# Performance work log

Hardware: AMD Instinct MI355X
Metric: run time of the kernel (lower is better)

Reference implementation:

```python
"""One inference step of a 1-layer hybrid streaming encoder (parallel head groups).

Each layer: adaLN-modulated RMSNorm -> ONE combined input projection whose columns
are partitioned into
  group A (chunked gMLP spatial gating, 4 channel groups x 128): u | v | SiLU gate
  group B (HGRN2, 4 heads, key/state dim 128, value dim 128): q | f | i | SiLU gate
-> per-group token mixing -> concat(A, B) -> ONE output projection -> adaLN-gated residual.
Final adaLN-modulated RMSNorm.

Inputs:
  x_prompt (BATCH, SEQ, D_MODEL), x_sample (DEC_BATCH, DEC_SEQ, D_MODEL)
  c_prompt (BATCH, D_MODEL), c_sample (DEC_BATCH, D_MODEL)
  state_hgrn (DEPTH, DEC_BATCH, B_HEADS, B_KEY_DIM, B_VAL_DIM): carried HGRN2 state
  weights (see setup_inputs)
Returns the tuple
  (y_prompt        (BATCH, SEQ, D_MODEL),
   y_sample        (DEC_BATCH, DEC_SEQ, D_MODEL),
   state_hgrn_prompt (DEPTH, BATCH, B_HEADS, B_KEY_DIM, B_VAL_DIM),
   state_hgrn_sample (DEPTH, DEC_BATCH, B_HEADS, B_KEY_DIM, B_VAL_DIM),
   state_gmlp_v_sample (DEPTH, DEC_BATCH, DEC_SEQ, A_WIDTH))
The gMLP group takes no state input: its 128-position chunks are aligned so the
sample frames (positions PAST_LEN..) open a new chunk; their normalised v rows are
returned as the state the rest of that chunk will need.
"""
import jax, jax.numpy as jnp
from jax import lax

D_MODEL = 1024
BATCH = 32
SEQ = 2048
DEPTH = 1
DEC_BATCH = 16
DEC_SEQ = 16

CHUNK = 64
D_MIX = D_MODEL
A_WIDTH = D_MIX // 2
B_WIDTH = D_MIX - A_WIDTH
GMLP_CHUNK = 128
A_GROUPS = 4
A_GROUP_DIM = A_WIDTH // A_GROUPS
B_HEADS = 4
B_KEY_DIM = B_WIDTH // B_HEADS
B_VAL_DIM = B_WIDTH // B_HEADS
B_FDIM = B_HEADS * B_KEY_DIM
HGRN_BLOCK = 32
EPS = 1e-6
IN_WIDTH = 3 * A_WIDTH + 2 * B_FDIM + 2 * B_WIDTH


def rmsnorm(x, g):
    xf = x.astype(jnp.float32)
    y = xf * lax.rsqrt(jnp.mean(xf * xf, axis=-1, keepdims=True) + EPS)
    return (y * g).astype(x.dtype)


def layernorm(x, g, b):
    xf = x.astype(jnp.float32)
    mu = jnp.mean(xf, axis=-1, keepdims=True)
    var = jnp.mean(jnp.square(xf - mu), axis=-1, keepdims=True)
    return ((xf - mu) * lax.rsqrt(var + EPS) * g + b).astype(x.dtype)


def hgrn2_chunkwise(q, k, v, log_f, S0, block):
    Bsz, T, H, DK = q.shape
    DV = v.shape[-1]
    N = T // block
    r = lambda t: t.reshape(Bsz, N, block, H, t.shape[-1])
    q, k, v, log_f = r(q), r(k), r(v), r(log_f)
    b = jnp.cumsum(log_f, axis=2)
    b_last = b[:, :, -1]
    q_dec = q * jnp.exp(b)
    k_inv = k * jnp.exp(-b)
    k_end = k * jnp.exp(b_last[:, :, None] - b)
    causal = jnp.tril(jnp.ones((block, block), dtype=bool))
    att = jnp.einsum('bnthd,bnshd->bnhts', q_dec, k_inv)
    att = jnp.where(causal, att, 0.0)
    o_intra = jnp.einsum('bnhts,bnshv->bnthv', att, v)
    dS = jnp.einsum('bnshd,bnshv->nbhdv', k_end, v)
    decay = jnp.moveaxis(jnp.exp(b_last), 1, 0)

    def step(S, inp):
        dec, ds = inp
        return dec[..., None] * S + ds, S

    S_fin, S_start = lax.scan(step, S0, (decay, dS))
    o_inter = jnp.einsum('bnthd,nbhdv->bnthv', q_dec, S_start)
    o = (o_intra + o_inter).reshape(Bsz, T, H, DV)
    return o, S_fin


def mixer_layer(x, c, S0, lb, norm_g, w_ada, b_ada, w_in, ln_v_g, ln_v_b, w_sp, b_sp,
                gnorm_g, w_out):
    Bsz, L, _ = x.shape
    mod = jax.nn.silu(c) @ w_ada + b_ada
    shift, scale, gate = jnp.split(mod, 3, axis=-1)
    h = rmsnorm(x, norm_g) * (1.0 + scale[:, None]) + shift[:, None]
    z = h @ w_in
    o1 = A_WIDTH; o2 = o1 + A_WIDTH; o3 = o2 + A_WIDTH
    o4 = o3 + B_FDIM; o5 = o4 + B_FDIM; o6 = o5 + B_WIDTH
    u, v, ga = z[..., :o1], z[..., o1:o2], z[..., o2:o3]
    qb, fb, ib, gb = z[..., o3:o4], z[..., o4:o5], z[..., o5:o6], z[..., o6:]

    v = layernorm(v, ln_v_g, ln_v_b)
    P = min(L, GMLP_CHUNK)
    N = L // P
    pos = jnp.arange(P)
    mask = (pos[None, :] // CHUNK) <= (pos[:, None] // CHUNK)
    Wm = jnp.where(mask[None], w_sp[:, :P, :P], 0.0)
    vr = v.reshape(Bsz, N, P, A_GROUPS, A_GROUP_DIM)
    sp = jnp.einsum('gij,bnjgc->bnigc', Wm, vr) + jnp.transpose(b_sp[:, :P])[None, None, :, :, None]
    a_out = u * sp.reshape(Bsz, L, A_WIDTH).astype(u.dtype) * jax.nn.silu(ga)

    qf = jax.nn.silu(qb.astype(jnp.float32)).reshape(Bsz, L, B_HEADS, B_KEY_DIM)
    fg = lb + (1.0 - lb) * jax.nn.sigmoid(fb.astype(jnp.float32))
    kf = (1.0 - fg).reshape(Bsz, L, B_HEADS, B_KEY_DIM)
    log_f = jnp.log(fg).reshape(Bsz, L, B_HEADS, B_KEY_DIM)
    vf = ib.astype(jnp.float32).reshape(Bsz, L, B_HEADS, B_VAL_DIM)
    block = HGRN_BLOCK if L % HGRN_BLOCK == 0 else L
    o, S_fin = hgrn2_chunkwise(qf, kf, log_f, vf, S0, block) if False else hgrn2_chunkwise(qf, kf, vf, log_f, S0, block)
    o = rmsnorm(o, gnorm_g.reshape(B_HEADS, B_VAL_DIM)).reshape(Bsz, L, B_WIDTH)
    b_out = o.astype(x.dtype) * jax.nn.silu(gb)

    out = jnp.concatenate([a_out, b_out], axis=-1) @ w_out
    x = x + gate[:, None] * out
    return x, S_fin, v


def setup_inputs(seed: int = 0) -> dict:
    key = jax.random.key(seed)
    ks = jax.random.split(key, 20)
    f32 = jnp.float32
    nrm = lambda k, s: jax.random.normal(k, s, f32)
    return {
        'x_prompt': nrm(ks[0], (BATCH, SEQ, D_MODEL)),
        'x_sample': nrm(ks[1], (DEC_BATCH, DEC_SEQ, D_MODEL)),
        'c_prompt': nrm(ks[2], (BATCH, D_MODEL)),
        'c_sample': nrm(ks[3], (DEC_BATCH, D_MODEL)),
        'state_hgrn': 0.5 * nrm(ks[4], (DEPTH, DEC_BATCH, B_HEADS, B_KEY_DIM, B_VAL_DIM)),
        'norm_g': 1.0 + 0.02 * nrm(ks[5], (DEPTH, D_MODEL)),
        'w_ada': 0.5 * D_MODEL ** -0.5 * nrm(ks[6], (DEPTH, D_MODEL, 3 * D_MODEL)),
        'b_ada': 0.02 * nrm(ks[7], (DEPTH, 3 * D_MODEL)),
        'w_in': D_MODEL ** -0.5 * nrm(ks[8], (DEPTH, D_MODEL, IN_WIDTH)),
        'ln_v_g': 1.0 + 0.02 * nrm(ks[9], (DEPTH, A_WIDTH)),
        'ln_v_b': 0.02 * nrm(ks[10], (DEPTH, A_WIDTH)),
        'w_sp': GMLP_CHUNK ** -0.5 * nrm(ks[11], (DEPTH, A_GROUPS, GMLP_CHUNK, GMLP_CHUNK)),
        'b_sp': 1.0 + 0.1 * nrm(ks[12], (DEPTH, A_GROUPS, GMLP_CHUNK)),
        'lb_logits': 0.1 * nrm(ks[13], (DEPTH + 1, B_FDIM)),
        'gnorm_g': 1.0 + 0.02 * nrm(ks[14], (DEPTH, B_WIDTH)),
        'w_out': D_MIX ** -0.5 * nrm(ks[15], (DEPTH, D_MIX, D_MODEL)),
        'g_final': 1.0 + 0.02 * nrm(ks[16], (D_MODEL,)),
        'w_ada_f': 0.5 * D_MODEL ** -0.5 * nrm(ks[17], (D_MODEL, 2 * D_MODEL)),
        'b_ada_f': 0.02 * nrm(ks[18], (2 * D_MODEL,)),
    }


def final_norm(x, c, g_final, w_ada_f, b_ada_f):
    mod = jax.nn.silu(c) @ w_ada_f + b_ada_f
    shift, scale = jnp.split(mod, 2, axis=-1)
    return rmsnorm(x, g_final) * (1.0 + scale[:, None]) + shift[:, None]


def reference(x_prompt, x_sample, c_prompt, c_sample, state_hgrn, norm_g, w_ada, b_ada,
              w_in, ln_v_g, ln_v_b, w_sp, b_sp, lb_logits, gnorm_g, w_out, g_final,
              w_ada_f, b_ada_f):
    lower = jnp.cumsum(jax.nn.softmax(lb_logits.astype(jnp.float32), axis=0), axis=0)
    xp, xs = x_prompt, x_sample
    Sp_list, Ss_list, vs_list = [], [], []
    for l in range(DEPTH):
        S0p = jnp.zeros((xp.shape[0], B_HEADS, B_KEY_DIM, B_VAL_DIM), jnp.float32)
        xp, Sp, _ = mixer_layer(xp, c_prompt, S0p, lower[l], norm_g[l], w_ada[l], b_ada[l],
                                w_in[l], ln_v_g[l], ln_v_b[l], w_sp[l], b_sp[l],
                                gnorm_g[l], w_out[l])
        xs, Ss, vs = mixer_layer(xs, c_sample, state_hgrn[l].astype(jnp.float32), lower[l],
                                 norm_g[l], w_ada[l], b_ada[l], w_in[l], ln_v_g[l],
                                 ln_v_b[l], w_sp[l], b_sp[l], gnorm_g[l], w_out[l])
        Sp_list.append(Sp)
        Ss_list.append(Ss)
        vs_list.append(vs)
    y_prompt = final_norm(xp, c_prompt, g_final, w_ada_f, b_ada_f)
    y_sample = final_norm(xs, c_sample, g_final, w_ada_f, b_ada_f)
    state_hgrn_prompt = jnp.stack(Sp_list)
    state_hgrn_sample = jnp.stack(Ss_list)
    state_gmlp_v_sample = jnp.stack(vs_list)
    return (y_prompt, y_sample, state_hgrn_prompt, state_hgrn_sample, state_gmlp_v_sample)
```

## Files before the change

kernel.hip:

```cpp
#include <hip/hip_runtime.h>
#include <hip/hip_cooperative_groups.h>
#include <cstdio>
namespace cg = cooperative_groups;

#define LAS __attribute__((address_space(3)))
#define DI __device__ __forceinline__
#define RMAP(r) ((size_t)((((r) >> 4) * bstr) + ((((r) & 7) << 1) | (((r) >> 3) & 1))))
typedef unsigned short bf16_t;
typedef short bf16x8 __attribute__((ext_vector_type(8)));
typedef short s16x4 __attribute__((ext_vector_type(4)));
typedef float f32x4 __attribute__((ext_vector_type(4)));
typedef float f32x2 __attribute__((ext_vector_type(2)));
typedef float f32x16 __attribute__((ext_vector_type(16)));
typedef unsigned u32x4 __attribute__((ext_vector_type(4)));
typedef unsigned u32x2 __attribute__((ext_vector_type(2)));
typedef __bf16 bf2_t __attribute__((ext_vector_type(2)));
typedef _Float16 h2_t __attribute__((ext_vector_type(2)));

constexpr int DM = 1024, SEQ = 2048, MP = 32 * 2048, MS = 256, MT = MP + MS, INW = 3584;
constexpr float EPS = 1e-6f;
constexpr int NTHREADS = 512;

constexpr size_t SZ_ROWS1024_BF = (size_t)MT * 1024 * 2;
constexpr size_t SZ_ROWS512_BF = (size_t)MT * 512 * 2;
constexpr size_t WS_HB = 0;
constexpr size_t WS_WINT = WS_HB + SZ_ROWS1024_BF;
constexpr size_t WS_WOUTT = WS_WINT + (size_t)INW * 1024 * 2;
constexpr size_t WS_MOD = WS_WOUTT + (size_t)1024 * 1024 * 2;
constexpr size_t WS_ROWSS = WS_MOD + (size_t)48 * 5120 * 4;
constexpr size_t WS_WM = WS_ROWSS + (size_t)MT * 4;
constexpr size_t WS_ZB = WS_WM + (size_t)4 * 128 * 128 * 2;
constexpr size_t WS_ZF = WS_ZB + 6 * SZ_ROWS512_BF;
constexpr size_t WS_MIX = WS_ZF + (size_t)MT * 512 * 2;
constexpr size_t WS_XNEW = WS_MIX + SZ_ROWS1024_BF;
constexpr size_t WS_BAR = WS_XNEW + SZ_ROWS1024_BF;
constexpr size_t WS_BAR_BYTES = 16384;
constexpr size_t WS_CTR = WS_BAR + 15360;
constexpr size_t WS_END = WS_BAR + WS_BAR_BYTES;

constexpr int LDS_BYTES = 144 * 1024;

struct Params {
    const float* x_prompt; const float* x_sample; const float* c_prompt; const float* c_sample; const float* state_in;
    const float* norm_g; const float* w_ada; const float* b_ada; const float* w_in; const float* ln_v_g; const float* ln_v_b;
    const float* w_sp; const float* b_sp; const float* lb_logits; const float* gnorm_g; const float* w_out; const float* g_final;
    const float* w_ada_f; const float* b_ada_f;
    float* y_prompt; float* y_sample; float* st_prompt; float* st_sample; float* v_sample;
    bf16_t* hb; bf16_t* winT; bf16_t* woutT; float* mod; float* rowss; bf16_t* wm;
    bf16_t* zu; bf16_t* zv; bf16_t* zga; bf16_t* zq; bf16_t* zi; bf16_t* zgb; unsigned short* zf;
    bf16_t* mix; bf16_t* xnew; unsigned* ctr; unsigned* bar;
    int ph_lo, ph_hi;
};

DI unsigned pk2(float lo, float hi) { f32x2 v = {lo, hi}; bf2_t r = __builtin_convertvector(v, bf2_t); return __builtin_bit_cast(unsigned, r); }
DI unsigned pkh2(float lo, float hi) { f32x2 v = {lo, hi}; h2_t r = __builtin_convertvector(v, h2_t); return __builtin_bit_cast(unsigned, r); }
DI f32x2 unpkh2(unsigned u) { return __builtin_convertvector(__builtin_bit_cast(h2_t, u), f32x2); }
DI float bflo(unsigned u) { return __uint_as_float(u << 16); }
DI float bfhi(unsigned u) { return __uint_as_float(u & 0xffff0000u); }
DI float bf1(bf16_t u) { return __uint_as_float(((unsigned)u) << 16); }
// ... 283 lines not shown
    __syncthreads();
    if (kh == 1) *(LAS f32x4*)(lds + (mt * 64 + lane) * 16) = acc;
    __syncthreads();
    if (kh == 0) { acc += *(const LAS f32x4*)(lds + (mt * 64 + lane) * 16);
        u32x2 w; w.x = pk2(acc[0], acc[1]); w.y = pk2(acc[2], acc[3]);
        *(u32x2*)(ob + ((size_t)MP + rb * 64 + mt * 16 + l16) * 1024 + cb * 16 + 4 * kg) = w; }
}

DI void p0_transpose_tile(const float* __restrict__ W, int ldw, bf16_t* __restrict__ Wt, int k0, int n0, int nsrc, LAS float* tile) {
    const int tid = threadIdx.x;
    { const int nn = tid & 63, kg = tid >> 6;
#pragma unroll
      for (int i = 0; i < 8; ++i) { const int kk = kg * 8 + i; tile[kk * 65 + nn] = W[(size_t)(k0 + kk) * ldw + nsrc + nn]; } }
    __syncthreads();
    { const int kp = tid & 31, ng = tid >> 5;
#pragma unroll
      for (int i = 0; i < 4; ++i) { const int nn = ng * 4 + i; const unsigned w = pk2(tile[(2 * kp) * 65 + nn], tile[(2 * kp + 1) * 65 + nn]);
          *(unsigned*)(Wt + (size_t)(n0 + nn) * 1024 + k0 + 2 * kp) = w; } }
    __syncthreads();
}

DI void p0_mod_item(int it, const Params& P, LAS float* sm) {
    const int tid = threadIdx.x, cg = tid & 7, rg = (tid >> 3) & 3, kq = tid >> 5;
    const int j0 = it * 32; const float* W; int ldw; const float* bias; int jc;
    if (j0 < 3072) { W = P.w_ada; ldw = 3072; bias = P.b_ada; jc = j0; } else { W = P.w_ada_f; ldw = 2048; bias = P.b_ada_f; jc = j0 - 3072; }
    f32x4 acc[12];
#pragma unroll
    for (int r = 0; r < 12; ++r) acc[r] = (f32x4){0.f, 0.f, 0.f, 0.f};
#pragma unroll 1
    for (int pass = 0; pass < 2; ++pass) {
        const float* Wp = W + (size_t)(pass * 512 + kq * 32) * ldw + jc + cg * 4;
        f32x4 wc[8];
#pragma unroll
        for (int kk = 0; kk < 8; ++kk) wc[kk] = *(const f32x4*)(Wp + (size_t)kk * ldw);
        __syncthreads();
        for (int e = tid; e < 48 * 512; e += NTHREADS) { const int r = e >> 9, kk = e & 511;
            const float x = (r < 32) ? P.c_prompt[r * 1024 + pass * 512 + kk] : P.c_sample[(r - 32) * 1024 + pass * 512 + kk];
            sm[kk * 52 + r] = silu_f(x); }
        __syncthreads();
#pragma unroll 1
        for (int bt = 0; bt < 4; ++bt) {
            f32x4 wn[8];
            const int nb = (bt + 1 < 4) ? bt + 1 : 3;
#pragma unroll
            for (int kk = 0; kk < 8; ++kk) wn[kk] = *(const f32x4*)(Wp + (size_t)(nb * 8 + kk) * ldw);
#pragma unroll
            for (int kk = 0; kk < 8; ++kk) { const int k = kq * 32 + bt * 8 + kk; const f32x4 w = wc[kk];
#pragma unroll
                for (int r4 = 0; r4 < 3; ++r4) { const f32x4 sv = *(const LAS f32x4*)(sm + k * 52 + rg * 12 + r4 * 4);
                    acc[r4 * 4 + 0] += w * sv[0]; acc[r4 * 4 + 1] += w * sv[1]; acc[r4 * 4 + 2] += w * sv[2]; acc[r4 * 4 + 3] += w * sv[3]; } }
#pragma unroll
            for (int kk = 0; kk < 8; ++kk) wc[kk] = wn[kk];
        }
    }
    __syncthreads();
#pragma unroll
    for (int r = 0; r < 12; ++r) *(LAS f32x4*)(sm + (kq * 48 + rg * 12 + r) * 32 + cg * 4) = acc[r];
    __syncthreads();
    for (int e = tid; e < 48 * 32; e += NTHREADS) { const int r = e >> 5, cc = e & 31; float sacc = bias[jc + cc];
#pragma unroll
        for (int q = 0; q < 16; ++q) sacc += sm[(q * 48 + r) * 32 + cc];
        P.mod[r * 5120 + j0 + cc] = sacc; }
    __syncthreads();
}

DI void phase0(const Params& P, LAS unsigned char* lds) {
    const int tid = threadIdx.x, G = gridDim.x, bid = blockIdx.x;
    LAS float* sm = (LAS float*)lds;
    for (int e = bid * NTHREADS + tid; e < 4 * 128 * 128; e += G * NTHREADS) { const int i = (e >> 7) & 127, j = e & 127;
        const float w = ((j >> 6) <= (i >> 6)) ? P.w_sp[e] : 0.f; P.wm[e] = (bf16_t)(pk2(w, 0.f) & 0xffffu); }
    constexpr int N_MOD = 160, N_TIN = 16 * 56, N_TOUT = 16 * 16;
    for (int it = bid; it < N_MOD; it += G) p0_mod_item(it, P, sm);
    LAS unsigned* qw = (LAS unsigned*)(lds + 140 * 1024);
    for (;;) {
        __syncthreads();
        if (tid == 0) *qw = atomicAdd(P.ctr + 2, 2u);
        __syncthreads();
        const int q0 = (int)*qw;
        if (q0 >= N_TIN + N_TOUT) break;
#pragma unroll 1
        for (int q = q0; q < q0 + 2 && q < N_TIN + N_TOUT; ++q) {
            if (q < N_TIN) { const int n0 = (q >> 4) * 64;
                const int src = (n0 < 1024) ? (((n0 & 255) < 128) ? (n0 >> 8) * 128 + (n0 & 127) : 1024 + (n0 >> 8) * 128 + (n0 & 127)) : (n0 < 1536 ? n0 - 512 : n0);
                p0_transpose_tile(P.w_in, INW, P.winT, (q & 15) * 64, n0, src, sm); }
            else { const int q2 = q - N_TIN; p0_transpose_tile(P.w_out, 1024, P.woutT, (q2 & 15) * 64, (q2 >> 4) * 64, (q2 >> 4) * 64, sm); }
        }
    }
}

DI void p1_rows(const float* __restrict__ xrows, bf16_t* __restrict__ hrows, int nrows, int bstr, const float* modb, const float* norm_g, LAS float* sm) {
    const int tid = threadIdx.x, wave = tid >> 6, lane = tid & 63;
    __syncthreads();
    for (int k = tid; k < 1024; k += NTHREADS) { sm[k] = norm_g[k] * (1.f + modb[1024 + k]); sm[1024 + k] = modb[k]; }
    __syncthreads();
// ... 185 lines not shown
          for (int j = 0; j < 16; ++j) s += P.w_sp[(g * 128 + i) * 128 + j] * vcol[j];
          const size_t row = (size_t)MP + b * 16 + i;
          const float o = bf1(P.zu[row * 512 + c]) * s;
          P.mix[row * 1024 + c] = (bf16_t)(pk2(o, 0.f) & 0xffffu); } }
}

constexpr int HG_QD = 0, HG_KI = 8704, HG_KE = 17408, HG_VT = 27648, HG_DEC = 37888, HG_OB = 38400, HG_SS = 55296, HG_STRIDE = 55808;
constexpr int HG_GN = 2 * HG_STRIDE;
DI bf16x8 pack8(const f32x16& x, int s) {
    u32x4 p; p.x = pk2(x[8 * s + 0], x[8 * s + 1]); p.y = pk2(x[8 * s + 2], x[8 * s + 3]); p.z = pk2(x[8 * s + 4], x[8 * s + 5]); p.w = pk2(x[8 * s + 6], x[8 * s + 7]);
    return __builtin_bit_cast(bf16x8, p);
}
DI f32x2 quad_bcast(f32x2 v, int j) {
    f32x2 r;
    if (j == 0) { r.x = dpp_f<0x00>(v.x); r.y = dpp_f<0x00>(v.y); }
    else if (j == 1) { r.x = dpp_f<0x55>(v.x); r.y = dpp_f<0x55>(v.y); }
    else if (j == 2) { r.x = dpp_f<0xAA>(v.x); r.y = dpp_f<0xAA>(v.y); }
    else { r.x = dpp_f<0xFF>(v.x); r.y = dpp_f<0xFF>(v.y); }
    return r;
}
struct HgCtx { size_t rowbase, hbase; int hc, wave, lane, r, hh, rsw, pq, pd0, pv2, ptq, ft, fv0; };
#define HG_BARRIER() do { asm volatile("s_waitcnt lgkmcnt(0)" ::: "memory"); __builtin_amdgcn_s_barrier(); asm volatile("" ::: "memory"); } while (0)
DI void hg_prep_iter(const int it, const HgCtx& C, const Params& P, LAS unsigned char* lds,
                unsigned (&Lfg)[8], unsigned (&Lq)[8], unsigned (&Lw)[8], u32x4& Lg0, u32x4& Lg1,
                const unsigned (&Ufg)[8], const unsigned (&Uq)[8], const unsigned (&Uw)[8], const u32x4& Ug0, const u32x4& Ug1) {
    const int hc = C.hc;
    {
        { const int nb = (it + 2 < 64) ? it + 2 : 63;
          const size_t t0 = C.hbase + (size_t)nb * 32 * 128;
          const unsigned short* zfp = P.zf + t0 + C.pq * 8 * 128 + C.pd0;
          const bf16_t* zqp = P.zq + t0 + C.pq * 8 * 128 + C.pd0;
#pragma unroll
          for (int t = 0; t < 8; ++t) { Lfg[t] = *(const unsigned*)(zfp + t * 128); Lq[t] = *(const unsigned*)(zqp + t * 128); }
          const unsigned* zip = (const unsigned*)(P.zi + t0 + C.ptq * 8 * 128) + C.pv2;
#pragma unroll
          for (int i = 0; i < 8; ++i) Lw[i] = zip[i * 64];
          const int gbk = (it < 64) ? it : 63;
          const bf16_t* gp = P.zgb + C.hbase + ((size_t)gbk * 32 + C.ft) * 128 + C.fv0;
          Lg0 = *(const u32x4*)(gp); Lg1 = *(const u32x4*)(gp + 8); }
        if (it < 64) {
            LAS unsigned char* B = lds + (it & 1) * HG_STRIDE;
            { f32x2 kv[8];
#pragma unroll
              for (int t = 0; t < 8; ++t) kv[t] = unpkh2(Ufg[t]);
              f32x2 pown = (f32x2){1.f, 1.f} - kv[0];
#pragma unroll
              for (int t = 1; t < 8; ++t) pown *= ((f32x2){1.f, 1.f} - kv[t]);
              const f32x2 p0 = quad_bcast(pown, 0), p1 = quad_bcast(pown, 1), p2 = quad_bcast(pown, 2), p3 = quad_bcast(pown, 3);
              const f32x2 c01 = p0 * p1, c012 = c01 * p2, dec = c012 * p3;
              f32x2 eb = (C.pq == 0) ? (f32x2){1.f, 1.f} : (C.pq == 1) ? p0 : (C.pq == 2) ? c01 : c012;
              f32x2 ie; ie.x = frcp(eb.x); ie.y = frcp(eb.y);
              float kex[8], key[8];
#pragma unroll
              for (int tt = 0; tt < 8; ++tt) {
                  const f32x2 k = kv[tt], fg = (f32x2){1.f, 1.f} - k;
                  f32x2 rf; rf.x = frcp(fg.x); rf.y = frcp(fg.y);
                  eb *= fg; ie *= rf;
                  const f32x2 qf = {bflo(Uq[tt]), bfhi(Uq[tt])};
                  const f32x2 qd = qf * eb, ki = k * ie, ke = ki * dec;
                  const int t = C.pq * 8 + tt;
                  const int off = t * 272 + ((C.pd0 * 2) ^ (C.pq << 5));
                  *(LAS unsigned*)(B + HG_QD + off) = pk2(qd.x, qd.y);
                  *(LAS unsigned*)(B + HG_KI + off) = pk2(ki.x, ki.y);
                  kex[tt] = ke.x; key[tt] = ke.y;
              }
              *(LAS u32x4*)(B + HG_KE + C.pd0 * 80 + C.pq * 16) = (u32x4){pk2(kex[0], kex[1]), pk2(kex[2], kex[3]), pk2(kex[4], kex[5]), pk2(kex[6], kex[7])};
              *(LAS u32x4*)(B + HG_KE + (C.pd0 + 1) * 80 + C.pq * 16) = (u32x4){pk2(key[0], key[1]), pk2(key[2], key[3]), pk2(key[4], key[5]), pk2(key[6], key[7])};
              if (C.pq == 0) *(LAS f32x2*)(B + HG_DEC + C.pd0 * 4) = dec; }
            { u32x4 lo, hi;
              lo.x = (Uw[0] & 0xffffu) | (Uw[1] << 16); lo.y = (Uw[2] & 0xffffu) | (Uw[3] << 16); lo.z = (Uw[4] & 0xffffu) | (Uw[5] << 16); lo.w = (Uw[6] & 0xffffu) | (Uw[7] << 16);
              hi.x = (Uw[0] >> 16) | (Uw[1] & 0xffff0000u); hi.y = (Uw[2] >> 16) | (Uw[3] & 0xffff0000u); hi.z = (Uw[4] >> 16) | (Uw[5] & 0xffff0000u); hi.w = (Uw[6] >> 16) | (Uw[7] & 0xffff0000u);
              *(LAS u32x4*)(B + HG_VT + (2 * C.pv2) * 80 + C.ptq * 16) = lo;
              *(LAS u32x4*)(B + HG_VT + (2 * C.pv2 + 1) * 80 + C.ptq * 16) = hi; }
        }
        if (it >= 2) {
            LAS unsigned char* B = lds + (it & 1) * HG_STRIDE;
            const int ft = C.ft, fv0 = C.fv0;
            const size_t row = C.rowbase + (size_t)(it - 2) * 32 + ft;
            LAS float* SSp = (LAS float*)(B + HG_SS);
            const float ss = SSp[ft] + SSp[32 + ft] + SSp[64 + ft] + SSp[96 + ft];
            const float rstd = rsqrtf(ss * (1.f / 128.f) + EPS);
            const float sg[16] = {bflo(Ug0.x), bfhi(Ug0.x), bflo(Ug0.y), bfhi(Ug0.y), bflo(Ug0.z), bfhi(Ug0.z), bflo(Ug0.w), bfhi(Ug0.w),
                                  bflo(Ug1.x), bfhi(Ug1.x), bflo(Ug1.y), bfhi(Ug1.y), bflo(Ug1.z), bfhi(Ug1.z), bflo(Ug1.w), bfhi(Ug1.w)};
            float o[16];
#pragma unroll
            for (int q4 = 0; q4 < 4; ++q4) { const f32x4 ov = *(const LAS f32x4*)(B + HG_OB + ft * 528 + (fv0 + q4 * 4) * 4); const f32x4 gn = *(const LAS f32x4*)(lds + HG_GN + (fv0 + q4 * 4) * 4);
#pragma unroll
                for (int j = 0; j < 4; ++j) o[q4 * 4 + j] = ov[j] * rstd * gn[j] * sg[q4 * 4 + j]; }
            u32x4 w0, w1; w0.x = pk2(o[0], o[1]); w0.y = pk2(o[2], o[3]); w0.z = pk2(o[4], o[5]); w0.w = pk2(o[6], o[7]);
            w1.x = pk2(o[8], o[9]); w1.y = pk2(o[10], o[11]); w1.z = pk2(o[12], o[13]); w1.w = pk2(o[14], o[15]);
            bf16_t* mp = P.mix + row * 1024 + 512 + hc + fv0;
            *(u32x4*)(mp) = w0; *(u32x4*)(mp + 8) = w1;
        }
    }
    HG_BARRIER();
}
DI void hg_state_iter(const int it, const HgCtx& C, LAS unsigned char* lds, f32x16 (&S)[4]) {
    const int r = C.r, hh = C.hh;
    if (it >= 1 && it <= 64) {
        LAS unsigned char* B = lds + ((it - 1) & 1) * HG_STRIDE;
        const int sl = C.wave, rsw = C.rsw;
        bf16x8 fk[8], fq[8];
#pragma unroll
        for (int ks = 0; ks < 8; ++ks) { const int co = ((16 * ks + 8 * hh) * 2) ^ rsw;
            fk[ks] = *(const LAS bf16x8*)(B + HG_KI + r * 272 + co); fq[ks] = *(const LAS bf16x8*)(B + HG_QD + r * 272 + co); }
        s16x4 vlo[2], vhi[2], qlo[4][2], qhi[4][2];
#pragma unroll
        for (int st = 0; st < 2; ++st) { vlo[st] = *(const LAS s16x4*)(B + HG_VT + (sl * 32 + r) * 80 + 2 * (16 * st + 4 * hh)); vhi[st] = *(const LAS s16x4*)(B + HG_VT + (sl * 32 + r) * 80 + 2 * (16 * st + 4 * hh) + 16); }
#pragma unroll
        for (int dt = 0; dt < 4; ++dt)
#pragma unroll
            for (int st = 0; st < 2; ++st) { const int co = (2 * (32 * dt + 16 * st + 4 * hh)) ^ rsw;
                qlo[dt][st] = *(const LAS s16x4*)(B + HG_QD + r * 272 + co); qhi[dt][st] = *(const LAS s16x4*)(B + HG_QD + r * 272 + (co ^ 16)); }
        __builtin_amdgcn_sched_barrier(0);
        f32x16 at;
#pragma unroll
        for (int i = 0; i < 16; ++i) at[i] = 0.f;
#pragma unroll
        for (int ks = 0; ks < 8; ++ks) at = mfma32(fk[ks], fq[ks], at);
        bf16x8 fe[4][2], fv[2]; f32x4 dc[4][4];
#pragma unroll
        for (int st = 0; st < 2; ++st) fv[st] = *(const LAS bf16x8*)(B + HG_VT + (sl * 32 + r) * 80 + 2 * (16 * st + 8 * hh));
#pragma unroll
        for (int dt = 0; dt < 4; ++dt) {
#pragma unroll
            for (int st = 0; st < 2; ++st) fe[dt][st] = *(const LAS bf16x8*)(B + HG_KE + (32 * dt + r) * 80 + 2 * (16 * st + 8 * hh));
#pragma unroll
            for (int q = 0; q < 4; ++q) dc[dt][q] = *(const LAS f32x4*)(B + HG_DEC + (32 * dt + 8 * q + 4 * hh) * 4); }
        __builtin_amdgcn_sched_barrier(0);
#pragma unroll
        for (int i = 0; i < 16; ++i) if (crow(i, hh) > r) at[i] = 0.f;
        f32x16 o;
#pragma unroll
        for (int i = 0; i < 16; ++i) o[i] = 0.f;
#pragma unroll
        for (int st = 0; st < 2; ++st) { const bf16x8 xs = pack8(at, st);
            const bf16x8 a = __builtin_shufflevector(vlo[st], vhi[st], 0, 1, 2, 3, 4, 5, 6, 7);
            o = mfma32(a, xs, o); }
#pragma unroll
        for (int dt = 0; dt < 4; ++dt)
#pragma unroll
            for (int st = 0; st < 2; ++st) { const bf16x8 xs = pack8(S[dt], st);
                const bf16x8 pb = __builtin_shufflevector(qlo[dt][st], qhi[dt][st], 0, 1, 2, 3, 4, 5, 6, 7);
                o = mfma32(xs, pb, o); }
#pragma unroll
        for (int dt = 0; dt < 4; ++dt) {
#pragma unroll
            for (int q = 0; q < 4; ++q)
#pragma unroll
                for (int j = 0; j < 4; ++j) S[dt][4 * q + j] *= dc[dt][q][j];
#pragma unroll
            for (int st = 0; st < 2; ++st) S[dt] = mfma32(fe[dt][st], fv[st], S[dt]);
        }
        float ssum = 0.f;
#pragma unroll
        for (int i = 0; i < 16; ++i) ssum += o[i] * o[i];
        ssum += __shfl_xor(ssum, 32, 64);
#pragma unroll
        for (int q = 0; q < 4; ++q) *(LAS f32x4*)(B + HG_OB + r * 528 + (sl * 32 + 8 * q + 4 * hh) * 4) = (f32x4){o[4 * q], o[4 * q + 1], o[4 * q + 2], o[4 * q + 3]};
        if (hh == 0) ((LAS float*)(B + HG_SS))[sl * 32 + r] = ssum;
    }
    HG_BARRIER();
}
DI void hgrn_chain(int b, int h, const Params& P, LAS unsigned char* lds) {
    const int tid = threadIdx.x;
    HgCtx C;
    C.wave = __builtin_amdgcn_readfirstlane(tid >> 6); C.lane = tid & 63; C.r = C.lane & 31; C.hh = C.lane >> 5;
    C.rowbase = (size_t)b * SEQ; C.hbase = (size_t)(b * 4 + h) * 2048 * 128; C.hc = h * 128; C.rsw = ((C.r >> 3) & 3) << 5;
    const int ptid = tid & 255;
    C.pq = C.lane & 3; C.pd0 = (((ptid >> 6) * 16) + (C.lane >> 2)) * 2;
    C.pv2 = ptid & 63; C.ptq = ptid >> 6; C.ft = ptid >> 3; C.fv0 = (ptid & 7) * 16;
    __syncthreads();
    if (tid < 128) ((LAS float*)(lds + HG_GN))[tid] = P.gnorm_g[C.hc + tid];
    if (C.wave >= 4) {
        unsigned fgA[8], fgB[8], fgC[8]; unsigned qA[8], qB[8], qC[8], wA[8], wB[8], wC[8];
        u32x4 gA0 = {0u, 0u, 0u, 0u}, gA1 = gA0, gB0 = gA0, gB1 = gA0, gC0 = gA0, gC1 = gA0;
#pragma unroll
        for (int t = 0; t < 8; ++t) { fgA[t] = 0u; qA[t] = 0u; wA[t] = 0u; }
#pragma unroll
        for (int pb = 0; pb < 2; ++pb) {
            const size_t t0 = C.hbase + (size_t)pb * 32 * 128;
            const unsigned short* zfp = P.zf + t0 + C.pq * 8 * 128 + C.pd0;
            const bf16_t* zqp = P.zq + t0 + C.pq * 8 * 128 + C.pd0;
            const unsigned* zip = (const unsigned*)(P.zi + t0 + C.ptq * 8 * 128) + C.pv2;
#pragma unroll
            for (int t = 0; t < 8; ++t) {
                if (pb == 0) { fgB[t] = *(const unsigned*)(zfp + t * 128); qB[t] = *(const unsigned*)(zqp + t * 128); wB[t] = zip[t * 64]; }
                else { fgC[t] = *(const unsigned*)(zfp + t * 128); qC[t] = *(const unsigned*)(zqp + t * 128); wC[t] = zip[t * 64]; } }
        }
#pragma unroll 1
        for (int it = 0; it < 66; it += 3) {
            hg_prep_iter(it,     C, P, lds, fgA, qA, wA, gA0, gA1, fgB, qB, wB, gB0, gB1);
            hg_prep_iter(it + 1, C, P, lds, fgB, qB, wB, gB0, gB1, fgC, qC, wC, gC0, gC1);
            hg_prep_iter(it + 2, C, P, lds, fgC, qC, wC, gC0, gC1, fgA, qA, wA, gA0, gA1);
        }
    } else {
        f32x16 S[4];
#pragma unroll
        for (int dt = 0; dt < 4; ++dt)
#pragma unroll
            for (int i = 0; i < 16; ++i) S[dt][i] = 0.f;
#pragma unroll 1
        for (int it = 0; it < 66; ++it) hg_state_iter(it, C, lds, S);
        float* so = P.st_prompt + ((size_t)(b * 4 + h) * 128) * 128 + C.wave * 32 + C.r;
#pragma unroll
        for (int dt = 0; dt < 4; ++dt)
#pragma unroll
            for (int i = 0; i < 16; ++i) so[(size_t)(32 * dt + crow(i, C.hh)) * 128] = S[dt][i];
    }
}

DI void hgrn_sample(int b, int h, const Params& P, LAS unsigned char* lds) {
    int tid = threadIdx.x;
    asm volatile("" : "+v"(tid));
    LAS float* Q = (LAS float*)lds; LAS float* F = Q + 2048; LAS float* K = F + 2048; LAS float* VV = K + 2048; LAS float* OP = VV + 2048;
    const int hc = h * 128;
    __syncthreads();
    for (int e = tid; e < 2048; e += NTHREADS) { const int t = e >> 7, d = e & 127; const size_t row = (size_t)MP + b * 16 + t;
        const size_t ho = hoff((int)row, h) + d;
        const float f = 1.f - (float)__builtin_bit_cast(_Float16, P.zf[ho]);
        Q[e] = bf1(P.zq[ho]); F[e] = f; K[e] = 1.f - f; VV[e] = bf1(P.zi[ho]); }
    __syncthreads();
    { const int v = tid & 127, dq = tid >> 7;
      float S[32];
      const float* sin_ = P.state_in + ((size_t)(b * 4 + h) * 128 + dq * 32) * 128 + v;
#pragma unroll
// ... 27 lines not shown
    cg::grid_group grid = cg::this_grid();
    const int G = gridDim.x, bid = blockIdx.x;
    const int lo = P.ph_lo, hi = P.ph_hi;
    if (hi < 0) grid.sync();
    volatile LAS unsigned* bst = (volatile LAS unsigned*)(lds + 140 * 1024 + 64);
    if (threadIdx.x < 2) bst[threadIdx.x] = 0u;
    __syncthreads();
    const XcdBarrier xbar = xcd_barrier_post(P.bar, bst);
#define IN(k) (lo <= (k) && (k) < hi)
#define SEAM(k) do { if (IN(k) && IN((k) + 1)) xcd_barrier(xbar); } while (0)

    if (IN(0)) phase0(P, lds);
    SEAM(0);

    if (IN(1)) {
        for (int w = bid; w < 256; w += G)
            p1_rows(P.x_prompt + (size_t)w * 256 * 1024, P.hb + (size_t)w * 256 * 1024, 256, 16, P.mod + (w >> 3) * 5120, P.norm_g, (LAS float*)lds);
        for (int w = bid; w < 16; w += G)
            p1_rows(P.x_sample + (size_t)w * 16 * 1024, P.hb + ((size_t)MP + w * 16) * 1024, 16, 16, P.mod + (32 + w) * 5120, P.norm_g, (LAS float*)lds);
    }
    SEAM(1);

    if (IN(2)) {
        { const int dly = ((bid >> 3) & 7) * 8 + (bid & 7);
          for (int i = 0; i < dly; ++i) __builtin_amdgcn_s_sleep(8); }
        pg8::Gemm g{P.hb, P.winT, MT, INW, DM}; pg8::StaticOrder S; S.init(MT, INW, G, bid);
        EpiZ E{P.zu, P.zf, P.lb_logits};
        pg8::gemm_phase<EpiZ, pg8::StaticOrder>(lds, g, S, E);
    }
    SEAM(2);

    if (IN(3)) {
        if (bid < 128) hgrn_chain(bid >> 2, bid & 3, P, lds);
        LAS unsigned* qw = (LAS unsigned*)(lds + 140 * 1024);
        for (;;) {
            __syncthreads();
            if (threadIdx.x == 0) *qw = atomicAdd(P.ctr, 1u);
            __syncthreads();
            const int i = (int)*qw;
            if (i >= 512 + 16 + 64) break;
            if (i < 512) gmlp_item(i >> 4, i & 15, P, lds);
            else if (i < 528) gmlp_sample(i - 512, P, lds);
            else { const int q = i - 528; hgrn_sample(q >> 2, q & 3, P, lds); }
        }
    }
    SEAM(3);

// ... 23 lines not shown
extern "C" void kernel_launch(void* const* d_in, const int* in_sizes, int n_in, void* d_out, int out_size, void* d_ws, size_t ws_size, hipStream_t stream) {
    static int grid_blocks = 0;
    if (!grid_blocks) {
        int dev = 0, cus = 0, per_cu = 0;
        hipGetDevice(&dev);
        hipDeviceGetAttribute(&cus, hipDeviceAttributeMultiprocessorCount, dev);
        hipFuncSetAttribute((const void*)fwd_mega, hipFuncAttributeMaxDynamicSharedMemorySize, LDS_BYTES);
        hipOccupancyMaxActiveBlocksPerMultiprocessor(&per_cu, (const void*)fwd_mega, NTHREADS, LDS_BYTES);
        if (per_cu < 1) { fprintf(stderr, "kernel_launch: occupancy query returned %d\n", per_cu); per_cu = 1; }
        (void)hipGetLastError();
        grid_blocks = cus * 1;
        if (ws_size < WS_END) fprintf(stderr, "kernel_launch: workspace too small: %zu < %zu\n", ws_size, (size_t)WS_END);
    }
    Params p{};
    const float* const* in = (const float* const*)d_in;
    p.x_prompt = in[0]; p.x_sample = in[1]; p.c_prompt = in[2]; p.c_sample = in[3]; p.state_in = in[4];
    p.norm_g = in[5]; p.w_ada = in[6]; p.b_ada = in[7]; p.w_in = in[8]; p.ln_v_g = in[9]; p.ln_v_b = in[10];
    p.w_sp = in[11]; p.b_sp = in[12]; p.lb_logits = in[13]; p.gnorm_g = in[14]; p.w_out = in[15]; p.g_final = in[16];
    p.w_ada_f = in[17]; p.b_ada_f = in[18];
    float* out = (float*)d_out;
    p.y_prompt = out; p.y_sample = out + (size_t)MP * 1024; p.st_prompt = p.y_sample + (size_t)MS * 1024;
    p.st_sample = p.st_prompt + (size_t)32 * 4 * 128 * 128; p.v_sample = p.st_sample + (size_t)16 * 4 * 128 * 128;
    unsigned char* ws = (unsigned char*)d_ws;
    p.hb = (bf16_t*)(ws + WS_HB); p.winT = (bf16_t*)(ws + WS_WINT); p.woutT = (bf16_t*)(ws + WS_WOUTT); p.mod = (float*)(ws + WS_MOD);
    p.rowss = (float*)(ws + WS_ROWSS); p.wm = (bf16_t*)(ws + WS_WM);
    bf16_t* zb = (bf16_t*)(ws + WS_ZB); const size_t zs = (size_t)MT * 512;
    p.zu = zb; p.zv = zb + zs; p.zga = zb + 2 * zs; p.zq = zb + 3 * zs; p.zi = zb + 4 * zs; p.zgb = zb + 5 * zs; p.zf = (unsigned short*)(ws + WS_ZF);
    p.mix = (bf16_t*)(ws + WS_MIX); p.xnew = (bf16_t*)(ws + WS_XNEW); p.ctr = (unsigned*)(ws + WS_CTR); p.bar = (unsigned*)(ws + WS_BAR);
    (void)hipMemsetAsync(ws + WS_BAR, 0, WS_BAR_BYTES, stream);
#if MK_N_LAUNCHES == 1
    p.ph_lo = 0; p.ph_hi = 6;
    void* args[] = {&p};
    hipError_t e = hipLaunchCooperativeKernel((const void*)fwd_mega, dim3(grid_blocks), dim3(NTHREADS), args, LDS_BYTES, stream);
    if (e != hipSuccess) fprintf(stderr, "cooperative launch failed: %s (grid %d)\n", hipGetErrorString(e), grid_blocks);
#else
    for (int ph = 0; ph < 6; ++ph) { p.ph_lo = ph; p.ph_hi = ph + 1;
        hipLaunchKernelGGL(fwd_mega, dim3(grid_blocks), dim3(NTHREADS), LDS_BYTES, stream, p); }
#endif
}
```

Before: 1.010 ms.

## Split adaLN modulation GEMV over K with atomics and move gate output to state waves

The modulation projection is split into 640 items, four K-chunks per column block, and partial sums are combined with atomicAdd into a zeroed buffer that now sits inside the memset region. This spreads the small GEMV across more blocks. In the HGRN chain, the output gating and write-back move from the prep waves to the state waves, which double-buffer the gate loads. The GEMM start stagger is also widened. The atomics make the float summation order nondeterministic, and the rebalance may lengthen the state-wave critical path.

```diff
diff --git a/kernel.hip b/kernel.hip
--- a/kernel.hip
+++ b/kernel.hip
@@ -34,7 +34,8 @@
 constexpr size_t WS_MIX = WS_ZF + (size_t)MT * 512 * 2;
 constexpr size_t WS_XNEW = WS_MIX + SZ_ROWS1024_BF;
 constexpr size_t WS_BAR = WS_XNEW + SZ_ROWS1024_BF;
-constexpr size_t WS_BAR_BYTES = 16384;
+constexpr size_t WS_MODZ = WS_BAR + 16384;
+constexpr size_t WS_BAR_BYTES = 16384 + (size_t)48 * 5120 * 4;
 constexpr size_t WS_CTR = WS_BAR + 15360;
 constexpr size_t WS_END = WS_BAR + WS_BAR_BYTES;
 
@@ -364,45 +365,38 @@
 
 DI void p0_mod_item(int it, const Params& P, LAS float* sm) {
     const int tid = threadIdx.x, cg = tid & 7, rg = (tid >> 3) & 3, kq = tid >> 5;
-    const int j0 = it * 32; const float* W; int ldw; const float* bias; int jc;
+    const int cb = it >> 2, kc = it & 3, kbase = kc * 256;
+    const int j0 = cb * 32; const float* W; int ldw; const float* bias; int jc;
     if (j0 < 3072) { W = P.w_ada; ldw = 3072; bias = P.b_ada; jc = j0; } else { W = P.w_ada_f; ldw = 2048; bias = P.b_ada_f; jc = j0 - 3072; }
+    const float* Wp = W + (size_t)(kbase + kq * 16) * ldw + jc + cg * 4;
+    f32x4 w[16];
+#pragma unroll
+    for (int kk = 0; kk < 16; ++kk) w[kk] = *(const f32x4*)(Wp + (size_t)kk * ldw);
     f32x4 acc[12];
 #pragma unroll
     for (int r = 0; r < 12; ++r) acc[r] = (f32x4){0.f, 0.f, 0.f, 0.f};
-#pragma unroll 1
-    for (int pass = 0; pass < 2; ++pass) {
-        const float* Wp = W + (size_t)(pass * 512 + kq * 32) * ldw + jc + cg * 4;
-        f32x4 wc[8];
-#pragma unroll
-        for (int kk = 0; kk < 8; ++kk) wc[kk] = *(const f32x4*)(Wp + (size_t)kk * ldw);
-        __syncthreads();
-        for (int e = tid; e < 48 * 512; e += NTHREADS) { const int r = e >> 9, kk = e & 511;
-            const float x = (r < 32) ? P.c_prompt[r * 1024 + pass * 512 + kk] : P.c_sample[(r - 32) * 1024 + pass * 512 + kk];
-            sm[kk * 52 + r] = silu_f(x); }
-        __syncthreads();
-#pragma unroll 1
-        for (int bt = 0; bt < 4; ++bt) {
-            f32x4 wn[8];
-            const int nb = (bt + 1 < 4) ? bt + 1 : 3;
-#pragma unroll
-            for (int kk = 0; kk < 8; ++kk) wn[kk] = *(const f32x4*)(Wp + (size_t)(nb * 8 + kk) * ldw);
-#pragma unroll
-            for (int kk = 0; kk < 8; ++kk) { const int k = kq * 32 + bt * 8 + kk; const f32x4 w = wc[kk];
-#pragma unroll
-                for (int r4 = 0; r4 < 3; ++r4) { const f32x4 sv = *(const LAS f32x4*)(sm + k * 52 + rg * 12 + r4 * 4);
-                    acc[r4 * 4 + 0] += w * sv[0]; acc[r4 * 4 + 1] += w * sv[1]; acc[r4 * 4 + 2] += w * sv[2]; acc[r4 * 4 + 3] += w * sv[3]; } }
-#pragma unroll
-            for (int kk = 0; kk < 8; ++kk) wc[kk] = wn[kk];
-        }
+    __syncthreads();
+    for (int e = tid; e < 48 * 256; e += NTHREADS) { const int r = e >> 8, kk = e & 255;
+        const float x = (r < 32) ? P.c_prompt[r * 1024 + kbase + kk] : P.c_sample[(r - 32) * 1024 + kbase + kk];
+        sm[kk * 52 + r] = silu_f(x); }
+    __syncthreads();
+#pragma unroll
+    for (int half = 0; half < 2; ++half) {
+#pragma unroll
+        for (int k8 = 0; k8 < 8; ++k8) { const int kk = half * 8 + k8, k = kq * 16 + kk; const f32x4 wv = w[kk];
+#pragma unroll
+            for (int r4 = 0; r4 < 3; ++r4) { const f32x4 sv = *(const LAS f32x4*)(sm + k * 52 + rg * 12 + r4 * 4);
+                acc[r4 * 4 + 0] += wv * sv[0]; acc[r4 * 4 + 1] += wv * sv[1]; acc[r4 * 4 + 2] += wv * sv[2]; acc[r4 * 4 + 3] += wv * sv[3]; } }
+        __builtin_amdgcn_sched_barrier(0);
     }
     __syncthreads();
 #pragma unroll
     for (int r = 0; r < 12; ++r) *(LAS f32x4*)(sm + (kq * 48 + rg * 12 + r) * 32 + cg * 4) = acc[r];
     __syncthreads();
-    for (int e = tid; e < 48 * 32; e += NTHREADS) { const int r = e >> 5, cc = e & 31; float sacc = bias[jc + cc];
+    for (int e = tid; e < 48 * 32; e += NTHREADS) { const int r = e >> 5, cc = e & 31; float sacc = (kc == 0) ? bias[jc + cc] : 0.f;
 #pragma unroll
         for (int q = 0; q < 16; ++q) sacc += sm[(q * 48 + r) * 32 + cc];
-        P.mod[r * 5120 + j0 + cc] = sacc; }
+        atomicAdd(P.mod + r * 5120 + j0 + cc, sacc); }
     __syncthreads();
 }
 
@@ -411,7 +405,7 @@
     LAS float* sm = (LAS float*)lds;
     for (int e = bid * NTHREADS + tid; e < 4 * 128 * 128; e += G * NTHREADS) { const int i = (e >> 7) & 127, j = e & 127;
         const float w = ((j >> 6) <= (i >> 6)) ? P.w_sp[e] : 0.f; P.wm[e] = (bf16_t)(pk2(w, 0.f) & 0xffffu); }
-    constexpr int N_MOD = 160, N_TIN = 16 * 56, N_TOUT = 16 * 16;
+    constexpr int N_MOD = 640, N_TIN = 16 * 56, N_TOUT = 16 * 16;
     for (int it = bid; it < N_MOD; it += G) p0_mod_item(it, P, sm);
     LAS unsigned* qw = (LAS unsigned*)(lds + 140 * 1024);
     for (;;) {
@@ -643,8 +637,8 @@
 struct HgCtx { size_t rowbase, hbase; int hc, wave, lane, r, hh, rsw, pq, pd0, pv2, ptq, ft, fv0; };
 #define HG_BARRIER() do { asm volatile("s_waitcnt lgkmcnt(0)" ::: "memory"); __builtin_amdgcn_s_barrier(); asm volatile("" ::: "memory"); } while (0)
 DI void hg_prep_iter(const int it, const HgCtx& C, const Params& P, LAS unsigned char* lds,
-                unsigned (&Lfg)[8], unsigned (&Lq)[8], unsigned (&Lw)[8], u32x4& Lg0, u32x4& Lg1,
-                const unsigned (&Ufg)[8], const unsigned (&Uq)[8], const unsigned (&Uw)[8], const u32x4& Ug0, const u32x4& Ug1) {
+                unsigned (&Lfg)[8], unsigned (&Lq)[8], unsigned (&Lw)[8],
+                const unsigned (&Ufg)[8], const unsigned (&Uq)[8], const unsigned (&Uw)[8]) {
     const int hc = C.hc;
     {
         { const int nb = (it + 2 < 64) ? it + 2 : 63;
@@ -655,10 +649,7 @@
           for (int t = 0; t < 8; ++t) { Lfg[t] = *(const unsigned*)(zfp + t * 128); Lq[t] = *(const unsigned*)(zqp + t * 128); }
           const unsigned* zip = (const unsigned*)(P.zi + t0 + C.ptq * 8 * 128) + C.pv2;
 #pragma unroll
-          for (int i = 0; i < 8; ++i) Lw[i] = zip[i * 64];
-          const int gbk = (it < 64) ? it : 63;
-          const bf16_t* gp = P.zgb + C.hbase + ((size_t)gbk * 32 + C.ft) * 128 + C.fv0;
-          Lg0 = *(const u32x4*)(gp); Lg1 = *(const u32x4*)(gp + 8); }
+          for (int i = 0; i < 8; ++i) Lw[i] = zip[i * 64]; }
         if (it < 64) {
             LAS unsigned char* B = lds + (it & 1) * HG_STRIDE;
             { f32x2 kv[8];
@@ -694,6 +685,82 @@
               *(LAS u32x4*)(B + HG_VT + (2 * C.pv2) * 80 + C.ptq * 16) = lo;
               *(LAS u32x4*)(B + HG_VT + (2 * C.pv2 + 1) * 80 + C.ptq * 16) = hi; }
         }
+    }
+    HG_BARRIER();
+}
+DI void hg_state_iter(const int it, const HgCtx& C, const Params& P, LAS unsigned char* lds, f32x16 (&S)[4],
+                      u32x4& Lg0, u32x4& Lg1, const u32x4& Ug0, const u32x4& Ug1) {
+    const int r = C.r, hh = C.hh, hc = C.hc;
+    { const int gbk = (it >= 1) ? ((it - 1 < 64) ? it - 1 : 63) : 0;
+      const bf16_t* gp = P.zgb + C.hbase + ((size_t)gbk * 32 + C.ft) * 128 + C.fv0;
+      Lg0 = *(const u32x4*)(gp); Lg1 = *(const u32x4*)(gp + 8); }
+    if (it >= 1 && it <= 64) {
+        LAS unsigned char* B = lds + ((it - 1) & 1) * HG_STRIDE;
+        const int sl = C.wave, rsw = C.rsw;
+        bf16x8 fk[8], fq[8];
+#pragma unroll
+        for (int ks = 0; ks < 8; ++ks) { const int co = ((16 * ks + 8 * hh) * 2) ^ rsw;
+            fk[ks] = *(const LAS bf16x8*)(B + HG_KI + r * 272 + co); fq[ks] = *(const LAS bf16x8*)(B + HG_QD + r * 272 + co); }
+        s16x4 vlo[2], vhi[2], qlo[4][2], qhi[4][2];
+#pragma unroll
+        for (int st = 0; st < 2; ++st) { vlo[st] = *(const LAS s16x4*)(B + HG_VT + (sl * 32 + r) * 80 + 2 * (16 * st + 4 * hh)); vhi[st] = *(const LAS s16x4*)(B + HG_VT + (sl * 32 + r) * 80 + 2 * (16 * st + 4 * hh) + 16); }
+#pragma unroll
+        for (int dt = 0; dt < 4; ++dt)
+#pragma unroll
+            for (int st = 0; st < 2; ++st) { const int co = (2 * (32 * dt + 16 * st + 4 * hh)) ^ rsw;
+                qlo[dt][st] = *(const LAS s16x4*)(B + HG_QD + r * 272 + co); qhi[dt][st] = *(const LAS s16x4*)(B + HG_QD + r * 272 + (co ^ 16)); }
+        __builtin_amdgcn_sched_barrier(0);
+        f32x16 at;
+#pragma unroll
+        for (int i = 0; i < 16; ++i) at[i] = 0.f;
+#pragma unroll
+        for (int ks = 0; ks < 8; ++ks) at = mfma32(fk[ks], fq[ks], at);
+        __builtin_amdgcn_sched_barrier(0);
+        bf16x8 fe[4][2], fv[2]; f32x4 dc[4][4];
+#pragma unroll
+        for (int st = 0; st < 2; ++st) fv[st] = *(const LAS bf16x8*)(B + HG_VT + (sl * 32 + r) * 80 + 2 * (16 * st + 8 * hh));
+#pragma unroll
+        for (int dt = 0; dt < 4; ++dt) {
+#pragma unroll
+            for (int st = 0; st < 2; ++st) fe[dt][st] = *(const LAS bf16x8*)(B + HG_KE + (32 * dt + r) * 80 + 2 * (16 * st + 8 * hh)); }
+        __builtin_amdgcn_sched_barrier(0);
+#pragma unroll
+        for (int i = 0; i < 16; ++i) if (crow(i, hh) > r) at[i] = 0.f;
+        f32x16 o;
+#pragma unroll
+        for (int i = 0; i < 16; ++i) o[i] = 0.f;
+#pragma unroll
+        for (int st = 0; st < 2; ++st) { const bf16x8 xs = pack8(at, st);
+            const bf16x8 a = __builtin_shufflevector(vlo[st], vhi[st], 0, 1, 2, 3, 4, 5, 6, 7);
+            o = mfma32(a, xs, o); }
+#pragma unroll
+        for (int dt = 0; dt < 4; ++dt)
+#pragma unroll
+            for (int st = 0; st < 2; ++st) { const bf16x8 xs = pack8(S[dt], st);
+                const bf16x8 pb = __builtin_shufflevector(qlo[dt][st], qhi[dt][st], 0, 1, 2, 3, 4, 5, 6, 7);
+                o = mfma32(xs, pb, o); }
+        __builtin_amdgcn_sched_barrier(0);
+#pragma unroll
+        for (int dt = 0; dt < 4; ++dt)
+#pragma unroll
+            for (int q = 0; q < 4; ++q) dc[dt][q] = *(const LAS f32x4*)(B + HG_DEC + (32 * dt + 8 * q + 4 * hh) * 4);
+#pragma unroll
+        for (int dt = 0; dt < 4; ++dt) {
+#pragma unroll
+            for (int q = 0; q < 4; ++q)
+#pragma unroll
+                for (int j = 0; j < 4; ++j) S[dt][4 * q + j] *= dc[dt][q][j];
+#pragma unroll
+            for (int st = 0; st < 2; ++st) S[dt] = mfma32(fe[dt][st], fv[st], S[dt]);
+        }
+        float ssum = 0.f;
+#pragma unroll
+        for (int i = 0; i < 16; ++i) ssum += o[i] * o[i];
+        ssum += __shfl_xor(ssum, 32, 64);
+#pragma unroll
+        for (int q = 0; q < 4; ++q) *(LAS f32x4*)(B + HG_OB + r * 528 + (sl * 32 + 8 * q + 4 * hh) * 4) = (f32x4){o[4 * q], o[4 * q + 1], o[4 * q + 2], o[4 * q + 3]};
+        if (hh == 0) ((LAS float*)(B + HG_SS))[sl * 32 + r] = ssum;
+    }
         if (it >= 2) {
             LAS unsigned char* B = lds + (it & 1) * HG_STRIDE;
             const int ft = C.ft, fv0 = C.fv0;
@@ -713,74 +780,6 @@
             bf16_t* mp = P.mix + row * 1024 + 512 + hc + fv0;
             *(u32x4*)(mp) = w0; *(u32x4*)(mp + 8) = w1;
         }
-    }
-    HG_BARRIER();
-}
-DI void hg_state_iter(const int it, const HgCtx& C, LAS unsigned char* lds, f32x16 (&S)[4]) {
-    const int r = C.r, hh = C.hh;
-    if (it >= 1 && it <= 64) {
-        LAS unsigned char* B = lds + ((it - 1) & 1) * HG_STRIDE;
-        const int sl = C.wave, rsw = C.rsw;
-        bf16x8 fk[8], fq[8];
-#pragma unroll
-        for (int ks = 0; ks < 8; ++ks) { const int co = ((16 * ks + 8 * hh) * 2) ^ rsw;
-            fk[ks] = *(const LAS bf16x8*)(B + HG_KI + r * 272 + co); fq[ks] = *(const LAS bf16x8*)(B + HG_QD + r * 272 + co); }
-        s16x4 vlo[2], vhi[2], qlo[4][2], qhi[4][2];
-#pragma unroll
-        for (int st = 0; st < 2; ++st) { vlo[st] = *(const LAS s16x4*)(B + HG_VT + (sl * 32 + r) * 80 + 2 * (16 * st + 4 * hh)); vhi[st] = *(const LAS s16x4*)(B + HG_VT + (sl * 32 + r) * 80 + 2 * (16 * st + 4 * hh) + 16); }
-#pragma unroll
-        for (int dt = 0; dt < 4; ++dt)
-#pragma unroll
-            for (int st = 0; st < 2; ++st) { const int co = (2 * (32 * dt + 16 * st + 4 * hh)) ^ rsw;
-                qlo[dt][st] = *(const LAS s16x4*)(B + HG_QD + r * 272 + co); qhi[dt][st] = *(const LAS s16x4*)(B + HG_QD + r * 272 + (co ^ 16)); }
-        __builtin_amdgcn_sched_barrier(0);
-        f32x16 at;
-#pragma unroll
-        for (int i = 0; i < 16; ++i) at[i] = 0.f;
-#pragma unroll
-        for (int ks = 0; ks < 8; ++ks) at = mfma32(fk[ks], fq[ks], at);
-        bf16x8 fe[4][2], fv[2]; f32x4 dc[4][4];
-#pragma unroll
-        for (int st = 0; st < 2; ++st) fv[st] = *(const LAS bf16x8*)(B + HG_VT + (sl * 32 + r) * 80 + 2 * (16 * st + 8 * hh));
-#pragma unroll
-        for (int dt = 0; dt < 4; ++dt) {
-#pragma unroll
-            for (int st = 0; st < 2; ++st) fe[dt][st] = *(const LAS bf16x8*)(B + HG_KE + (32 * dt + r) * 80 + 2 * (16 * st + 8 * hh));
-#pragma unroll
-            for (int q = 0; q < 4; ++q) dc[dt][q] = *(const LAS f32x4*)(B + HG_DEC + (32 * dt + 8 * q + 4 * hh) * 4); }
-        __builtin_amdgcn_sched_barrier(0);
-#pragma unroll
-        for (int i = 0; i < 16; ++i) if (crow(i, hh) > r) at[i] = 0.f;
-        f32x16 o;
-#pragma unroll
-        for (int i = 0; i < 16; ++i) o[i] = 0.f;
-#pragma unroll
-        for (int st = 0; st < 2; ++st) { const bf16x8 xs = pack8(at, st);
-            const bf16x8 a = __builtin_shufflevector(vlo[st], vhi[st], 0, 1, 2, 3, 4, 5, 6, 7);
-            o = mfma32(a, xs, o); }
-#pragma unroll
-        for (int dt = 0; dt < 4; ++dt)
-#pragma unroll
-            for (int st = 0; st < 2; ++st) { const bf16x8 xs = pack8(S[dt], st);
-                const bf16x8 pb = __builtin_shufflevector(qlo[dt][st], qhi[dt][st], 0, 1, 2, 3, 4, 5, 6, 7);
-                o = mfma32(xs, pb, o); }
-#pragma unroll
-        for (int dt = 0; dt < 4; ++dt) {
-#pragma unroll
-            for (int q = 0; q < 4; ++q)
-#pragma unroll
-                for (int j = 0; j < 4; ++j) S[dt][4 * q + j] *= dc[dt][q][j];
-#pragma unroll
-            for (int st = 0; st < 2; ++st) S[dt] = mfma32(fe[dt][st], fv[st], S[dt]);
-        }
-        float ssum = 0.f;
-#pragma unroll
-        for (int i = 0; i < 16; ++i) ssum += o[i] * o[i];
-        ssum += __shfl_xor(ssum, 32, 64);
-#pragma unroll
-        for (int q = 0; q < 4; ++q) *(LAS f32x4*)(B + HG_OB + r * 528 + (sl * 32 + 8 * q + 4 * hh) * 4) = (f32x4){o[4 * q], o[4 * q + 1], o[4 * q + 2], o[4 * q + 3]};
-        if (hh == 0) ((LAS float*)(B + HG_SS))[sl * 32 + r] = ssum;
-    }
     HG_BARRIER();
 }
 DI void hgrn_chain(int b, int h, const Params& P, LAS unsigned char* lds) {
@@ -795,7 +794,6 @@
     if (tid < 128) ((LAS float*)(lds + HG_GN))[tid] = P.gnorm_g[C.hc + tid];
     if (C.wave >= 4) {
         unsigned fgA[8], fgB[8], fgC[8]; unsigned qA[8], qB[8], qC[8], wA[8], wB[8], wC[8];
-        u32x4 gA0 = {0u, 0u, 0u, 0u}, gA1 = gA0, gB0 = gA0, gB1 = gA0, gC0 = gA0, gC1 = gA0;
 #pragma unroll
         for (int t = 0; t < 8; ++t) { fgA[t] = 0u; qA[t] = 0u; wA[t] = 0u; }
 #pragma unroll
@@ -811,9 +809,9 @@
         }
 #pragma unroll 1
         for (int it = 0; it < 66; it += 3) {
-            hg_prep_iter(it,     C, P, lds, fgA, qA, wA, gA0, gA1, fgB, qB, wB, gB0, gB1);
-            hg_prep_iter(it + 1, C, P, lds, fgB, qB, wB, gB0, gB1, fgC, qC, wC, gC0, gC1);
-            hg_prep_iter(it + 2, C, P, lds, fgC, qC, wC, gC0, gC1, fgA, qA, wA, gA0, gA1);
+            hg_prep_iter(it,     C, P, lds, fgA, qA, wA, fgB, qB, wB);
+            hg_prep_iter(it + 1, C, P, lds, fgB, qB, wB, fgC, qC, wC);
+            hg_prep_iter(it + 2, C, P, lds, fgC, qC, wC, fgA, qA, wA);
         }
     } else {
         f32x16 S[4];
@@ -821,8 +819,12 @@
         for (int dt = 0; dt < 4; ++dt)
 #pragma unroll
             for (int i = 0; i < 16; ++i) S[dt][i] = 0.f;
+        u32x4 gX0 = {0u, 0u, 0u, 0u}, gX1 = gX0, gY0 = gX0, gY1 = gX0;
 #pragma unroll 1
-        for (int it = 0; it < 66; ++it) hg_state_iter(it, C, lds, S);
+        for (int it = 0; it < 66; it += 2) {
+            hg_state_iter(it,     C, P, lds, S, gX0, gX1, gY0, gY1);
+            hg_state_iter(it + 1, C, P, lds, S, gY0, gY1, gX0, gX1);
+        }
         float* so = P.st_prompt + ((size_t)(b * 4 + h) * 128) * 128 + C.wave * 32 + C.r;
 #pragma unroll
         for (int dt = 0; dt < 4; ++dt)
@@ -896,7 +898,7 @@
     SEAM(1);
 
     if (IN(2)) {
-        { const int dly = ((bid >> 3) & 7) * 8 + (bid & 7);
+        { const int dly = ((bid >> 3) & 7) * 16 + (bid & 7) * 2;
           for (int i = 0; i < dly; ++i) __builtin_amdgcn_s_sleep(8); }
         pg8::Gemm g{P.hb, P.winT, MT, INW, DM}; pg8::StaticOrder S; S.init(MT, INW, G, bid);
         EpiZ E{P.zu, P.zf, P.lb_logits};
@@ -966,7 +968,7 @@
     p.y_prompt = out; p.y_sample = out + (size_t)MP * 1024; p.st_prompt = p.y_sample + (size_t)MS * 1024;
     p.st_sample = p.st_prompt + (size_t)32 * 4 * 128 * 128; p.v_sample = p.st_sample + (size_t)16 * 4 * 128 * 128;
     unsigned char* ws = (unsigned char*)d_ws;
-    p.hb = (bf16_t*)(ws + WS_HB); p.winT = (bf16_t*)(ws + WS_WINT); p.woutT = (bf16_t*)(ws + WS_WOUTT); p.mod = (float*)(ws + WS_MOD);
+    p.hb = (bf16_t*)(ws + WS_HB); p.winT = (bf16_t*)(ws + WS_WINT); p.woutT = (bf16_t*)(ws + WS_WOUTT); p.mod = (float*)(ws + WS_MODZ);
     p.rowss = (float*)(ws + WS_ROWSS); p.wm = (bf16_t*)(ws + WS_WM);
     bf16_t* zb = (bf16_t*)(ws + WS_ZB); const size_t zs = (size_t)MT * 512;
     p.zu = zb; p.zv = zb + zs; p.zga = zb + 2 * zs; p.zq = zb + 3 * zs; p.zi = zb + 4 * zs; p.zgb = zb + 5 * zs; p.zf = (unsigned short*)(ws + WS_ZF);
```

After: 967.9 us. 1.04x faster.
